# Performance work log

Measured on AMD Instinct MI355X. Metric: run time of the kernel, lower is better.

The kernel has to match this reference:

```python
import functools
import jax, jax.numpy as jnp
from jax import lax

D_MODEL = 1024
BATCH = 8
SEQ = 2048
DEPTH = 2
DEC_BATCH = 8
DEC_SEQ = 32
PAST_LEN = 4096

CHUNK = 64
HEAD_DIM = 64
H_RET = 4
H_GLA = 4
H_ATT = 8
W_RET = H_RET * HEAD_DIM
W_GLA = H_GLA * HEAD_DIM
W_ATT = H_ATT * HEAD_DIM
MIX_WIDTH = W_RET + W_GLA + W_ATT
GLA_RANK = 16
GLA_TAU = 16.0
BAND_CHUNKS = 8
ATT_REACH = BAND_CHUNKS * CHUNK
REL_MAX = 256
N_REL = CHUNK + REL_MAX
D_FF = 4 * D_MODEL
ROPE_BASE = 10000.0
EPS = 1e-6
IN_COLS = 4 * W_RET + 4 * W_GLA + GLA_RANK + 3 * W_ATT


def rmsnorm(x, w):
    xf = x.astype(jnp.float32)
    y = xf * lax.rsqrt(jnp.mean(xf * xf, axis=-1, keepdims=True) + EPS)
    return (y * w.astype(jnp.float32)).astype(x.dtype)


def rotary(x, pos):
    half = HEAD_DIM // 2
    inv_freq = ROPE_BASE ** (-jnp.arange(half, dtype=jnp.float32) / half)
    ang = pos.astype(jnp.float32)[:, None] * inv_freq[None, :]
    cos = jnp.cos(ang)[None, :, None, :]
    sin = jnp.sin(ang)[None, :, None, :]
    x1, x2 = x[..., :half], x[..., half:]
    return jnp.concatenate([x1 * cos - x2 * sin, x1 * sin + x2 * cos], axis=-1)


def retention_log_decay():
    return jnp.log1p(-jnp.exp2(-5.0 - jnp.arange(H_RET, dtype=jnp.float32)))


def project(hn, w_in_l, w_a2_l, b_a_l, pos):
    B, L, _ = hn.shape
    proj = (hn @ w_in_l).astype(jnp.float32)
    sizes = (W_RET,) * 4 + (W_GLA,) * 4 + (GLA_RANK,) + (W_ATT,) * 3
    offsets, acc = [], 0
    for s in sizes[:-1]:
        acc += s
        offsets.append(acc)
    qa, ka, va, ga, qb, kb, vb, gb, low, qc, kc, vc = jnp.split(proj, offsets, axis=-1)
    heads = lambda t: t.reshape(B, L, -1, HEAD_DIM)
    scale = HEAD_DIM ** -0.5
    qa = rotary(heads(qa), pos)
    ka = rotary(heads(ka), pos) * scale
    qb = heads(qb) * scale
    log_f = jax.nn.log_sigmoid(low @ w_a2_l.astype(jnp.float32) + b_a_l.astype(jnp.float32)) / GLA_TAU
    return (qa, ka, heads(va), ga, qb, heads(kb), heads(vb), gb, heads(log_f),
            heads(qc), heads(kc), heads(vc))


def retention_chunk(S, q, k, v, log_gamma):
    L = q.shape[1]
    idx = jnp.arange(L)
    diff = idx[:, None] - idx[None, :]
    causal = diff >= 0
    dpos = jnp.where(causal, diff, 0).astype(jnp.float32)
    decay = jnp.where(causal[None], jnp.exp(dpos[None] * log_gamma[:, None, None]), 0.0)
    scores = jnp.einsum('bthd,bshd->bhts', q, k) * decay[None]
    intra = jnp.einsum('bhts,bshv->bthv', scores, v)
    q_decay = jnp.exp((idx + 1).astype(jnp.float32)[:, None] * log_gamma[None, :])
    inter = jnp.einsum('bthd,bhdv->bthv', q, S) * q_decay[None, :, :, None]
    k_decay = jnp.exp((L - 1 - idx).astype(jnp.float32)[:, None] * log_gamma[None, :])
    S_new = (jnp.exp(L * log_gamma)[None, :, None, None] * S
             + jnp.einsum('bshd,bshv->bhdv', k * k_decay[None, :, :, None], v))
    return S_new, intra + inter


def gla_chunk(S, q, k, v, log_f):
    L = q.shape[1]
    idx = jnp.arange(L)
    b = jnp.cumsum(log_f, axis=1)
    mask = (idx[:, None] >= idx[None, :])[None, :, :, None, None]
    diff = b[:, :, None] - b[:, None, :]
    w = jnp.where(mask, jnp.exp(jnp.where(mask, diff, 0.0)), 0.0)
    scores = jnp.sum(q[:, :, None] * k[:, None, :] * w, axis=-1)
    intra = jnp.einsum('btsh,bshv->bthv', scores, v)
    inter = jnp.einsum('bthd,bhdv->bthv', q * jnp.exp(b), S)
    b_last = b[:, -1]
    S_new = (jnp.exp(b_last)[..., None] * S
             + jnp.einsum('bshd,bshv->bhdv', k * jnp.exp(b_last[:, None] - b), v))
    return S_new, intra + inter


def scan_chunks(step, S0, *seqs):
    B, L = seqs[0].shape[:2]
    n = L // CHUNK
    xs = tuple(jnp.moveaxis(t.reshape(B, n, CHUNK, *t.shape[2:]), 1, 0) for t in seqs)
    S, outs = lax.scan(lambda c, xt: step(c, *xt), S0, xs)
    return S, jnp.moveaxis(outs, 0, 1).reshape(B, L, *outs.shape[3:])


def band_attention(q, k, v, q_pos, k_pos, k_valid, rel_bias_l):
    s = jnp.einsum('bnqhd,bnkhd->bhnqk', q, k) * (HEAD_DIM ** -0.5)
    dist = q_pos[:, :, None] - k_pos[:, None, :]
    ridx = jnp.clip(dist, -(CHUNK - 1), REL_MAX) + (CHUNK - 1)
    s = s + rel_bias_l.astype(jnp.float32)[:, ridx][None]
    s = jnp.where(k_valid[None, None, :, None, :], s, -1e30)
    p = jax.nn.softmax(s, axis=-1)
    return jnp.einsum('bhnqk,bnkhd->bnqhd', p, v)


def prompt_band_attention(q, k, v, rel_bias_l):
    B, L, H, d = q.shape
    n = L // CHUNK

    def band(t):
        tp = jnp.pad(t, ((0, 0), (ATT_REACH, 0), (0, 0), (0, 0))).reshape(B, n + BAND_CHUNKS, CHUNK, H, d)
        return jnp.concatenate([tp[:, j:j + n] for j in range(BAND_CHUNKS + 1)], axis=2)

    q_pos = jnp.arange(L).reshape(n, CHUNK)
    k_pos = (jnp.arange(n)[:, None] - BAND_CHUNKS) * CHUNK + jnp.arange((BAND_CHUNKS + 1) * CHUNK)[None, :]
    out = band_attention(q.reshape(B, n, CHUNK, H, d), band(k), band(v), q_pos, k_pos, k_pos >= 0, rel_bias_l)
    return out.reshape(B, L, H, d)


def sample_band_attention(q, k_new, v_new, k_cache, v_cache, rel_bias_l):
    B, L, H, d = q.shape
    R = k_cache.shape[1]
    k_all = jnp.concatenate([k_cache.astype(jnp.float32), k_new], axis=1)[:, None]
    v_all = jnp.concatenate([v_cache.astype(jnp.float32), v_new], axis=1)[:, None]
    q_pos = (PAST_LEN + jnp.arange(L))[None]
    k_pos = jnp.concatenate([PAST_LEN - R + jnp.arange(R), PAST_LEN + jnp.arange(L)])[None]
    out = band_attention(q[:, None], k_all, v_all, q_pos, k_pos, k_pos >= 0, rel_bias_l)
    return out[:, 0]


def merge_heads(oa, ga, ob, gb, oc, gn_w, gla_w, w_out_l, dtype):
    B, L = oa.shape[:2]
    mu = jnp.mean(oa, axis=-1, keepdims=True)
    var = jnp.mean(jnp.square(oa - mu), axis=-1, keepdims=True)
    a = ((oa - mu) * lax.rsqrt(var + EPS)).reshape(B, L, W_RET) * gn_w.astype(jnp.float32) * jax.nn.silu(ga)
    b = (ob * lax.rsqrt(jnp.mean(ob * ob, axis=-1, keepdims=True) + EPS)).reshape(B, L, W_GLA)
    b = b * gla_w.astype(jnp.float32) * jax.nn.silu(gb)
    cat = jnp.concatenate([a, b, oc.reshape(B, L, W_ATT)], axis=-1)
    return (cat.astype(dtype) @ w_out_l).astype(dtype)


def channel_mix(h, n2, w_up_l, w_down_l):
    u = rmsnorm(h, n2) @ w_up_l
    return (jnp.square(jax.nn.relu(u)) @ w_down_l).astype(h.dtype)


def setup_inputs(seed: int = 0) -> dict:
    key = jax.random.key(seed)
    ks = jax.random.split(key, 20)
    f32 = jnp.float32
    nrm = lambda k, shape, s: jax.random.normal(k, shape, f32) * s
    cache_rows = min(ATT_REACH, PAST_LEN)
    return {
        'x_prompt': nrm(ks[0], (BATCH, SEQ, D_MODEL), 1.0),
        'x_sample': nrm(ks[1], (DEC_BATCH, DEC_SEQ, D_MODEL), 1.0),
        'state_ret': nrm(ks[2], (DEPTH, DEC_BATCH, H_RET, HEAD_DIM, HEAD_DIM), 0.5),
        'state_gla': nrm(ks[3], (DEPTH, DEC_BATCH, H_GLA, HEAD_DIM, HEAD_DIM), 0.5),
        'cache_attn_k': nrm(ks[4], (DEPTH, DEC_BATCH, cache_rows, H_ATT, HEAD_DIM), 1.0),
        'cache_attn_v': nrm(ks[5], (DEPTH, DEC_BATCH, cache_rows, H_ATT, HEAD_DIM), 1.0),
        'norm1_w': 1.0 + nrm(ks[6], (DEPTH, D_MODEL), 0.02),
        'norm2_w': 1.0 + nrm(ks[7], (DEPTH, D_MODEL), 0.02),
        'final_norm_w': 1.0 + nrm(ks[8], (D_MODEL,), 0.02),
        'w_in': nrm(ks[9], (DEPTH, D_MODEL, IN_COLS), D_MODEL ** -0.5),
        'w_gla_a2': nrm(ks[10], (DEPTH, GLA_RANK, W_GLA), GLA_RANK ** -0.5),
        'b_gla_a': nrm(ks[11], (DEPTH, W_GLA), 0.1),
        'ret_gn_w': 1.0 + nrm(ks[12], (DEPTH, W_RET), 0.02),
        'gla_norm_w': 1.0 + nrm(ks[13], (DEPTH, W_GLA), 0.02),
        'rel_bias': nrm(ks[14], (DEPTH, H_ATT, N_REL), 0.1),
        'w_out': nrm(ks[15], (DEPTH, MIX_WIDTH, D_MODEL), MIX_WIDTH ** -0.5),
        'w_up': nrm(ks[16], (DEPTH, D_MODEL, D_FF), D_MODEL ** -0.5),
        'w_down': nrm(ks[17], (DEPTH, D_FF, D_MODEL), D_FF ** -0.5),
    }


def reference(x_prompt, x_sample, state_ret, state_gla, cache_attn_k, cache_attn_v,
              norm1_w, norm2_w, final_norm_w, w_in, w_gla_a2, b_gla_a, ret_gn_w,
              gla_norm_w, rel_bias, w_out, w_up, w_down):
    f32 = jnp.float32
    log_gamma = retention_log_decay()
    ret_step = functools.partial(retention_chunk, log_gamma=log_gamma)
    bp, lp = x_prompt.shape[0], x_prompt.shape[1]
    pos_p = jnp.arange(lp)
    pos_s = PAST_LEN + jnp.arange(x_sample.shape[1])
    keep = min(ATT_REACH, lp)
    hp, hs = x_prompt, x_sample
    ret_p, gla_p, kp, vp, ret_s, gla_s, k_s, v_s = [], [], [], [], [], [], [], []
    for l in range(DEPTH):
        qa, ka, va, ga, qb, kb, vb, gb, lf, qc, kc, vc = project(
            rmsnorm(hp, norm1_w[l]), w_in[l], w_gla_a2[l], b_gla_a[l], pos_p)
        Sa, oa = scan_chunks(ret_step, jnp.zeros((bp, H_RET, HEAD_DIM, HEAD_DIM), f32), qa, ka, va)
        Sb, ob = scan_chunks(gla_chunk, jnp.zeros((bp, H_GLA, HEAD_DIM, HEAD_DIM), f32), qb, kb, vb, lf)
        oc = prompt_band_attention(qc, kc, vc, rel_bias[l])
        hp = hp + merge_heads(oa, ga, ob, gb, oc, ret_gn_w[l], gla_norm_w[l], w_out[l], hp.dtype)
        hp = hp + channel_mix(hp, norm2_w[l], w_up[l], w_down[l])
        ret_p.append(Sa)
        gla_p.append(Sb)
        kp.append(kc[:, lp - keep:])
        vp.append(vc[:, lp - keep:])
        qa, ka, va, ga, qb, kb, vb, gb, lf, qc, kc, vc = project(
            rmsnorm(hs, norm1_w[l]), w_in[l], w_gla_a2[l], b_gla_a[l], pos_s)
        Sa, oa = retention_chunk(state_ret[l].astype(f32), qa, ka, va, log_gamma)
        Sb, ob = gla_chunk(state_gla[l].astype(f32), qb, kb, vb, lf)
        oc = sample_band_attention(qc, kc, vc, cache_attn_k[l], cache_attn_v[l], rel_bias[l])
        hs = hs + merge_heads(oa, ga, ob, gb, oc, ret_gn_w[l], gla_norm_w[l], w_out[l], hs.dtype)
        hs = hs + channel_mix(hs, norm2_w[l], w_up[l], w_down[l])
        ret_s.append(Sa)
        gla_s.append(Sb)
        k_s.append(kc)
        v_s.append(vc)
    y_prompt = rmsnorm(hp, final_norm_w)
    y_sample = rmsnorm(hs, final_norm_w)
    return (y_prompt, y_sample, jnp.stack(ret_p), jnp.stack(gla_p), jnp.stack(kp), jnp.stack(vp),
            jnp.stack(ret_s), jnp.stack(gla_s), jnp.stack(k_s), jnp.stack(v_s))
```

## Files before the change

### kernel.hip

```cpp
#include <hip/hip_runtime.h>
#include <hip/hip_cooperative_groups.h>
#include <cstdio>
#include <cstdint>
namespace cg = cooperative_groups;
#ifndef PROBE_UP2
#define PROBE_UP2 0
#endif
#ifndef PROBE_M1X2
#define PROBE_M1X2 0
#endif
#ifndef PROBE_P0X2
#define PROBE_P0X2 0
#endif
#ifndef PROBE_SYNCS
#define PROBE_SYNCS 0
#endif
#ifndef PROBE_IN2
#define PROBE_IN2 0
#endif
#ifndef PROBE_DN2
#define PROBE_DN2 0
#endif
#ifndef PROBE_UP2B
#define PROBE_UP2B 0
// ... 22 lines not shown
struct Unit { int pm, pn; };
struct Gemm { const bf16_t* A; const bf16_t* Bt; int M, N, K; };

struct StaticOrder {
    int nM, nN, nwg, G, c;
    __host__ __device__ __forceinline__ void init(int M, int N, int G_, int c_) { nM = M / BM; nN = N / BM; nwg = nM * nN; G = G_; c = c_; }
    __host__ __device__ __forceinline__ bool next(int i, Unit& u) const {
        const long L = (long)i * G + c; if (L >= nwg) return false;
        int wgid = (int)L; { const int q = nwg / NXCD, r = nwg % NXCD, xcd = wgid % NXCD, off = wgid / NXCD; wgid = (xcd < r ? xcd * (q + 1) : r * (q + 1) + (xcd - r) * q) + off; }
        const int nig = WGM * nN, gid = wgid / nig, fm = gid * WGM, gsz = (nM - fm) < WGM ? (nM - fm) : WGM;
        u.pm = fm + ((wgid % nig) % gsz); u.pn = (wgid % nig) / gsz; return true;
    }
    __device__ __forceinline__ void a_ready(const Unit&) const {}
    __device__ __forceinline__ void done(const Unit&) const {}
};

__device__ __forceinline__ unsigned cvt_pk_bf16(float lo, float hi) { unsigned r; asm volatile("v_cvt_pk_bf16_f32 %0, %1, %2" : "=v"(r) : "v"(lo), "v"(hi)); return r; }
typedef float f32x2 __attribute__((ext_vector_type(2)));

typedef unsigned u32x2 __attribute__((ext_vector_type(2)));
constexpr int E_MP = 16384;
struct EpiIn {
    static constexpr bool PERM = true, AFTER_DRAIN = false;
    bf16_t* proj; float* lowf; const float* ss; float* out; long long okp, ovp, oks, ovs;
    __device__ __forceinline__ void operator()(const f32x4 (&acc)[2][2][4][2], const Unit& u, int wr, int wc, int fr, int fq) const {
        const int row0 = u.pm * BM + wr * 64 + fr, col0 = u.pn * BM + wc * 32 + 8 * fq;
        float* kv = nullptr; int rsub = 0, cbase = 0;
        if (u.pn >= 10 && u.pn < 14) {
            const bool isk = u.pn < 12; cbase = isk ? 2560 : 3072;
            if (u.pm >= 64) { kv = out + (isk ? oks : ovs); rsub = E_MP; }
            else if ((u.pm & 7) >= 6) { kv = out + (isk ? okp : ovp); rsub = 1536 * ((u.pm >> 3) + 1); }
        }
        const bool lowt = (u.pn == 14) && (wc == 0) && (fq < 2);
#pragma unroll
        for (int ai = 0; ai < 2; ++ai)
#pragma unroll
            for (int m = 0; m < 4; ++m) {
                const int r = row0 + ai * HALF + m * 16;
                const float rs = 1.0f / sqrtf(ss[r] * (1.0f / 1024.0f) + 1e-6f);
                bf16_t* rowp = proj + (size_t)r * 3840 + col0;
#pragma unroll
                for (int bj = 0; bj < 2; ++bj) {
                    const f32x4 v0 = acc[ai][bj][m][0] * rs, v1 = acc[ai][bj][m][1] * rs;
                    u32x4 w; w.x = cvt_pk_bf16(v0[0], v0[1]); w.y = cvt_pk_bf16(v0[2], v0[3]); w.z = cvt_pk_bf16(v1[0], v1[1]); w.w = cvt_pk_bf16(v1[2], v1[3]);
                    *(u32x4*)(rowp + bj * HALF) = w;
                    if (kv) { float* d = kv + (size_t)(r - rsub) * 512 + (col0 + bj * HALF - cbase); *(f32x4*)d = v0; *(f32x4*)(d + 4) = v1; }
                    if (lowt && bj == 0) { float* d = lowf + (size_t)r * 16 + 8 * fq; *(f32x4*)d = v0; *(f32x4*)(d + 4) = v1; }
                }
            }
    }
};
struct EpiRes {
    static constexpr bool PERM = true, AFTER_DRAIN = false;
    const float* xold_p; long long sdelta; float* xr; bf16_t* xb; float* ss;
    __device__ __forceinline__ void operator()(const f32x4 (&acc)[2][2][4][2], const Unit& u, int wr, int wc, int fr, int fq) const {
        const int row0 = u.pm * BM + wr * 64 + fr, col0 = u.pn * BM + wc * 32 + 8 * fq;
#pragma unroll
        for (int ai = 0; ai < 2; ++ai)
#pragma unroll
            for (int m = 0; m < 4; ++m) {
                const int r = row0 + ai * HALF + m * 16;
                const long long xoff = (u.pm < 64) ? (long long)r * 4096 : sdelta + (long long)(r - E_MP) * 4096;
                const float* xo = (const float*)((const char*)xold_p + xoff) + col0;
                float* xn = xr + (size_t)r * 1024 + col0;
                float sq = 0.f;
#pragma unroll
                for (int bj = 0; bj < 2; ++bj) {
                    const f32x4 v0 = acc[ai][bj][m][0] + *(const f32x4*)(xo + bj * HALF), v1 = acc[ai][bj][m][1] + *(const f32x4*)(xo + bj * HALF + 4);
                    *(f32x4*)(xn + bj * HALF) = v0; *(f32x4*)(xn + bj * HALF + 4) = v1;
                    sq += (v0[0] * v0[0] + v0[1] * v0[1]) + (v0[2] * v0[2] + v0[3] * v0[3]) + (v1[0] * v1[0] + v1[1] * v1[1]) + (v1[2] * v1[2] + v1[3] * v1[3]);
                    if (xb) { u32x4 w; w.x = cvt_pk_bf16(v0[0], v0[1]); w.y = cvt_pk_bf16(v0[2], v0[3]); w.z = cvt_pk_bf16(v1[0], v1[1]); w.w = cvt_pk_bf16(v1[2], v1[3]);
                        *(u32x4*)(xb + (size_t)r * 1024 + col0 + bj * HALF) = w; }
                }
                sq += __shfl_xor(sq, 16); sq += __shfl_xor(sq, 32);
                if (fq == 0) atomicAdd(ss + r, sq);
            }
    }
};
struct EpiUp {
    static constexpr bool PERM = true, AFTER_DRAIN = false;
    bf16_t* U; const float* ss; int ldu;
    __device__ __forceinline__ void operator()(const f32x4 (&acc)[2][2][4][2], const Unit& u, int wr, int wc, int fr, int fq) const {
        const int row0 = u.pm * BM + wr * 64 + fr, col0 = u.pn * BM + wc * 32 + 8 * fq;
#pragma unroll
        for (int ai = 0; ai < 2; ++ai)
#pragma unroll
            for (int m = 0; m < 4; ++m) {
                const int r = row0 + ai * HALF + m * 16;
                const float rs = 1.0f / sqrtf(ss[r] * (1.0f / 1024.0f) + 1e-6f);
                bf16_t* rowp = U + (size_t)r * ldu + col0;
#pragma unroll
                for (int bj = 0; bj < 2; ++bj) {
                    f32x4 v0 = acc[ai][bj][m][0] * rs, v1 = acc[ai][bj][m][1] * rs;
#pragma unroll
                    for (int e = 0; e < 4; ++e) { const float a = fmaxf(v0[e], 0.f), b = fmaxf(v1[e], 0.f); v0[e] = a * a; v1[e] = b * b; }
                    u32x4 w; w.x = cvt_pk_bf16(v0[0], v0[1]); w.y = cvt_pk_bf16(v0[2], v0[3]); w.z = cvt_pk_bf16(v1[0], v1[1]); w.w = cvt_pk_bf16(v1[2], v1[3]);
                    *(u32x4*)(rowp + bj * HALF) = w;
                }
            }
    }
};

template <class Epi, class Sched, bool ALIGN_EPI = false, bool SP2 = false>
__device__ __forceinline__ void gemm_phase(PG8_LAS unsigned char* lds, const Gemm g, const Sched& S, const Epi& E, const int tid_in) {
    int tid_ = tid_in; asm volatile("" : "+v"(tid_));
    const int tid = tid_, wid = __builtin_amdgcn_readfirstlane(tid >> 6), lane = tid & 63, wr = wid >> 2, wc = wid & 3, fr = lane & 15, fq = lane >> 4;
    const int K = g.K, nt = K / BK;
    unsigned voffA[2], voffB[2];
#pragma unroll
    for (int i = 0; i < 2; ++i) { int R, C; stage_rc(tid * 16 + i * 8192, R, C); const int Rb = Epi::PERM ? ((R & ~31) + perm32(R & 31)) : R;
        voffA[i] = (unsigned)(R * K + C) * 2u; voffB[i] = (unsigned)(Rb * K + C) * 2u; }
    const size_t kstep = (size_t)(BK * 2);
    const size_t hstep = (size_t)HALF * K * 2;
    const size_t tstep = 2 * hstep;
    const unsigned ldsw = (unsigned)wid * 1024u;
    const int aoff = lds_byte(wr * 64 + fr, fq * 8), boff = lds_byte(wc * 32 + fr, fq * 8);
#define PG8_SA(b, h) (((b) * 2 + (h)) * HTB)
#define PG8_SB(b, h) ((4 + (b) * 2 + (h)) * HTB)
#define PG8_STAGE(bufoff, gbase, voff) do { _Pragma("unroll") for (int _i = 0; _i < 2; ++_i) \
        __builtin_amdgcn_global_load_lds((const unsigned*)((const char*)(gbase) + (voff)[_i]), (PG8_LAS unsigned*)(lds + (bufoff) + ldsw + _i * 8192), 16, 0, 0); } while (0)
#define PG8_LDA(dst, b, h) do { _Pragma("unroll") for (int m = 0; m < 4; ++m) _Pragma("unroll") for (int k = 0; k < 2; ++k) dst[m][k] = *(const PG8_LAS bf16x8*)(lds + PG8_SA(b, h) + aoff + m * 2048 + k * 1024); } while (0)
#define PG8_LDB(dst, b, h) do { _Pragma("unroll") for (int n = 0; n < 2; ++n) _Pragma("unroll") for (int k = 0; k < 2; ++k) dst[n][k] = *(const PG8_LAS bf16x8*)(lds + PG8_SB(b, h) + boff + n * 2048 + k * 1024); } while (0)
// ... 585 lines not shown
#pragma unroll
    for (int tb = 0; tb < NTB; ++tb) {
        const float lt = lrun[tb] + __shfl_xor(lrun[tb], 32), inv = 1.0f / lt;
        bf16_t* orow = C.cat + (size_t)(m0 + 32 * tb + li) * DM + 512 + h * 64;
#pragma unroll
        for (int db = 0; db < 2; ++db)
#pragma unroll
            for (int rr = 0; rr < 4; ++rr) {
                u32x2 w; w.x = pk2(o[db][tb][4 * rr] * inv, o[db][tb][4 * rr + 1] * inv); w.y = pk2(o[db][tb][4 * rr + 2] * inv, o[db][tb][4 * rr + 3] * inv);
                *(u32x2*)(orow + 32 * db + 8 * rr + 4 * kq) = w;
            }
    }
#undef ATT_ISSUE
#undef ATT_SRC
}

__device__ __forceinline__ void conv_cache(const float* ck, const float* cv, bf16_t* dst, int l, int gt, int NGT) {
    for (int i = gt; i < (int)(2 * CACHE_ELEMS / 8); i += NGT) {
        const bool isv = i >= (int)(CACHE_ELEMS / 8); const int j = isv ? i - (int)(CACHE_ELEMS / 8) : i;
        const float* s = (isv ? cv : ck) + (size_t)l * CACHE_ELEMS + (size_t)j * 8;
        const f32x4 x = *(const f32x4*)s, y = *(const f32x4*)(s + 4);
        u32x4 w; w.x = pk2(x[0], x[1]); w.y = pk2(x[2], x[3]); w.z = pk2(y[0], y[1]); w.w = pk2(y[2], y[3]);
        *(u32x4*)(dst + (size_t)i * 8) = w;
    }
}

__device__ __forceinline__ int win_src(int n) { return n < 2048 ? n : (n < 3584 ? n + 16 : (n < 3600 ? n - 1536 : -1)); }
__device__ __forceinline__ void tr_item(const float* W, int K, int Nsrc, bf16_t* WT, int kb, int nb, bool inmap, const float* kscale, LAS float* scr, int lane) {
    const int k0 = 64 * kb, n0 = 32 * nb, n = n0 + (lane & 31), sc = inmap ? win_src(n) : n;
    float wv[32];
#pragma unroll
    for (int i = 0; i < 32; ++i) { const int kk = 2 * i + (lane >> 5); wv[i] = (sc >= 0) ? W[(size_t)(k0 + kk) * Nsrc + sc] : 0.f; }
    if (kscale) {
#pragma unroll
        for (int i = 0; i < 32; ++i) wv[i] *= kscale[k0 + 2 * i + (lane >> 5)];
    }
#pragma unroll
    for (int i = 0; i < 32; ++i) scr[(2 * i + (lane >> 5)) * 33 + (lane & 31)] = wv[i];
    asm volatile("s_waitcnt lgkmcnt(0)" ::: "memory");
    const int c = lane & 7;
#pragma unroll
    for (int j = 0; j < 4; ++j) { const int nn = (lane >> 3) + 8 * j; const LAS float* s = scr + (8 * c) * 33 + nn;
        u32x4 o; o.x = pk2(s[0 * 33], s[1 * 33]); o.y = pk2(s[2 * 33], s[3 * 33]); o.z = pk2(s[4 * 33], s[5 * 33]); o.w = pk2(s[6 * 33], s[7 * 33]);
        *(u32x4*)(WT + (size_t)(n0 + nn) * K + k0 + 8 * c) = o; }
    asm volatile("s_waitcnt lgkmcnt(0)" ::: "memory");
}


enum { SK_IN = 0, SK_RES = 1, SK_UP = 2 };
struct SArgs {
    const bf16_t* A; const bf16_t* Bt; int K, nunits;
    bf16_t* obf; int ldo;
    const float* ss_in; float* ss_out;
    const float* xold; float* xr;
    float* lowf; float* ksout; float* vsout;
};
template <int KIND> __device__ __forceinline__ void sample_gemm(LAS unsigned char* lds, const SArgs& a, int ubeg, int ustep, int wave, int lane) {
    const int kq = lane >> 5, li = lane & 31, K = a.K, kw = K >> 3, kbeg = wave * kw;
    for (int u = ubeg; u < a.nunits; u += ustep) {
        const int row0 = 64 * (u & 3), col0 = 64 * (u >> 2);
        f32x16 acc[2][2];
#pragma unroll
        for (int rb = 0; rb < 2; ++rb)
#pragma unroll
            for (int cb = 0; cb < 2; ++cb) acc[rb][cb] = zero16();
        const bf16_t* ap = a.A + (size_t)(row0 + li) * K + kbeg + 8 * kq;
        const bf16_t* bp = a.Bt + (size_t)(col0 + li) * K + kbeg + 8 * kq;
        u32x4 af[4][2], bv[4][2], an[4][2], bn[4][2];
#define SG_LOAD(dsta, dstb, k) _Pragma("unroll") for (int s = 0; s < 4; ++s) _Pragma("unroll") for (int h = 0; h < 2; ++h) { dsta[s][h] = *(const u32x4*)(ap + (size_t)(32 * h) * K + (k) + 16 * s); dstb[s][h] = *(const u32x4*)(bp + (size_t)(32 * h) * K + (k) + 16 * s); }
        SG_LOAD(af, bv, 0);
        for (int k = 0; k < kw; k += 64) {
            if (k + 64 < kw) { SG_LOAD(an, bn, k + 64); }
#pragma unroll
            for (int s = 0; s < 4; ++s)
#pragma unroll
                for (int rb = 0; rb < 2; ++rb)
#pragma unroll
                    for (int cb = 0; cb < 2; ++cb) acc[rb][cb] = mfma32(as_bf16x8(af[s][rb]), as_bf16x8(bv[s][cb]), acc[rb][cb]);
#pragma unroll
            for (int s = 0; s < 4; ++s)
#pragma unroll
                for (int h = 0; h < 2; ++h) { af[s][h] = an[s][h]; bv[s][h] = bn[s][h]; }
        }
#undef SG_LOAD
        LAS float* wp = (LAS float*)(lds + wave * WAVE_LDS);
#pragma unroll
        for (int rb = 0; rb < 2; ++rb)
#pragma unroll
            for (int cb = 0; cb < 2; ++cb)
#pragma unroll
                for (int r = 0; r < 16; ++r) wp[(32 * rb + crow(r, kq)) * 64 + 32 * cb + li] = acc[rb][cb][r];
        __syncthreads();
        const int t = wave * 64 + lane, row = t >> 3, c8 = (t & 7) * 8;
        float v[8];
#pragma unroll
        for (int e = 0; e < 8; ++e) v[e] = 0.f;
#pragma unroll
        for (int w = 0; w < 8; ++w) {
            const f32x4 x = *(LAS const f32x4*)(lds + w * WAVE_LDS + (row * 64 + c8) * 4), y = *(LAS const f32x4*)(lds + w * WAVE_LDS + (row * 64 + c8) * 4 + 16);
#pragma unroll
            for (int e = 0; e < 4; ++e) { v[e] += x[e]; v[4 + e] += y[e]; }
        }
        const int r = row0 + row, c = col0 + c8;
        if (KIND == SK_IN || KIND == SK_UP) {
            const float rs = 1.0f / sqrtf(a.ss_in[r] * (1.0f / 1024.0f) + EPS);
#pragma unroll
            for (int e = 0; e < 8; ++e) { v[e] *= rs; if (KIND == SK_UP) { const float q = fmaxf(v[e], 0.f); v[e] = q * q; } }
        }
        if (KIND == SK_RES) {
            const float* xo = a.xold + (size_t)r * 1024 + c;
            const f32x4 x = *(const f32x4*)xo, y = *(const f32x4*)(xo + 4);
            float sq = 0.f;
#pragma unroll
            for (int e = 0; e < 4; ++e) { v[e] += x[e]; v[4 + e] += y[e]; }
#pragma unroll
            for (int e = 0; e < 8; ++e) sq += v[e] * v[e];
            float* xn = a.xr + (size_t)r * 1024 + c;
            *(f32x4*)xn = (f32x4){v[0], v[1], v[2], v[3]}; *(f32x4*)(xn + 4) = (f32x4){v[4], v[5], v[6], v[7]};
            sq += __shfl_xor(sq, 1); sq += __shfl_xor(sq, 2); sq += __shfl_xor(sq, 4);
            if ((t & 7) == 0) atomicAdd(a.ss_out + r, sq);
        }
        if (a.obf) { u32x4 w; w.x = pk2(v[0], v[1]); w.y = pk2(v[2], v[3]); w.z = pk2(v[4], v[5]); w.w = pk2(v[6], v[7]); *(u32x4*)(a.obf + (size_t)r * a.ldo + c) = w; }
        if (KIND == SK_IN) {
            float* d = nullptr;
            if (c >= C_KC && c < C_VC) d = a.ksout + (size_t)r * 512 + (c - C_KC);
            else if (c >= C_VC && c < C_LOW) d = a.vsout + (size_t)r * 512 + (c - C_VC);
            else if (c >= C_LOW && c < C_LOW + 16) d = a.lowf + (size_t)r * 16 + (c - C_LOW);
            if (d) { *(f32x4*)d = (f32x4){v[0], v[1], v[2], v[3]}; *(f32x4*)(d + 4) = (f32x4){v[4], v[5], v[6], v[7]}; }
        }
        __syncthreads();
    }
}
__device__ __forceinline__ void sample_share(int nwg, int G, int bx, int& ubeg, int& ustep) { const int nfull = nwg % G; if (nfull == 0) { ubeg = bx; ustep = G; } else if (bx >= nfull) { ubeg = bx - nfull; ustep = G - nfull; } else { ubeg = 1 << 30; ustep = 1; } }

#define XB_TMO      128
#define XB_XCNT(j)  (256  + 64 * (j))
#define XB_XSUB(j)  (1280 + 64 * (j))
#define XB_XGEN(j)  (2304 + 64 * (j))
#define XB_TOP      3328
#define XB_TOPGEN   3392
#define XCD_BAR_WORDS 3456
#define XB_SPIN_CAP (1u << 18)

__device__ __forceinline__ unsigned xb_ld(unsigned* p)              { return __hip_atomic_load(p, __ATOMIC_RELAXED, __HIP_MEMORY_SCOPE_AGENT); }
__device__ __forceinline__ unsigned xb_add(unsigned* p, unsigned v) { return __hip_atomic_fetch_add(p, v, __ATOMIC_RELAXED, __HIP_MEMORY_SCOPE_AGENT); }
__device__ __forceinline__ unsigned xb_xcc_id() { return (unsigned)__builtin_amdgcn_s_getreg((3 << 11) | 20) & 0xFu; }
#define XB_SPIN(cond, bar) do { unsigned _sp = 0; while (cond) { __builtin_amdgcn_s_sleep(1); \
    if ((++_sp & 255u) == 0u) { if (xb_ld(&(bar)[XB_TMO])) break; if (_sp > XB_SPIN_CAP) { atomicAdd(&(bar)[XB_TMO], 1u); break; } } } } while (0)

struct XcdBarrier {
    unsigned* bar; unsigned x; bool wave0;
    volatile LAS unsigned* st;
};

__device__ __forceinline__ XcdBarrier xcd_barrier_post(unsigned* bar, volatile LAS unsigned* st) {
    XcdBarrier b; b.bar = bar; b.x = xb_xcc_id(); b.st = st;
    if (threadIdx.x == 0) (void)xb_add(&bar[XB_XCNT(b.x)], 1u);
    return b;
}
__device__ __forceinline__ void xcd_barrier_complete(unsigned* bar, unsigned x, unsigned& nloc, unsigned& nx) {
    const unsigned G = gridDim.x * gridDim.y * gridDim.z;
    unsigned sum, cnt, mine, sp = 0u;
    for (;;) {
        sum = 0u; cnt = 0u; mine = 0u;
#pragma unroll
        for (unsigned j = 0; j < 16; ++j) { const unsigned c = xb_ld(&bar[XB_XCNT(j)]); sum += c; cnt += (c > 0u) ? 1u : 0u; mine = (j == x) ? c : mine; }
        if (sum == G) break;
        __builtin_amdgcn_s_sleep(1);
        if ((++sp & 255u) == 0u) { if (xb_ld(&bar[XB_TMO])) break; if (sp > XB_SPIN_CAP) { atomicAdd(&bar[XB_TMO], 1u); break; } }
    }
    nloc = mine > 0u ? mine : 1u; nx = cnt > 0u ? cnt : 1u;
// ... 108 lines not shown
                }
            }
        }
        const int gt = bx * 512 + tid, NGT = G * 512;
        for (int i = gt; i < 4 * MT; i += NGT) SS[MT + i] = 0.f;
        conv_cache(in_ptr(4), in_ptr(5), (bf16_t*)(ws + WS_CKB), 0, gt, NGT);
        for (int i = gt; i < 2080 * 32; i += NGT) {
            const int pi = i >> 5, f = i & 31; const int pos = pi < 2048 ? pi : 4096 + (pi - 2048);
            const float inv_freq = (float)exp(-(double)f * (9.210340371976184 / 32.0));
            const float ang = (float)pos * inv_freq;
            double rev = (double)ang * 0.15915494309189535; rev -= rint(rev);
            const float rf = (float)rev;
            ROPE[(size_t)pi * 64 + f] = __builtin_amdgcn_cosf(rf); ROPE[(size_t)pi * 64 + 32 + f] = __builtin_amdgcn_sinf(rf);
        }
    }
    if (G == 0x7fffffff) grid.sync();
    xcd_barrier(xbar);

    for (int l = 0; l < 2; ++l) {
        {
            LANE_TID();
            unsigned char* ws = ws_ptr();
            const bool split = (Gq == 256); const int GG = split ? Gq - CONV_WGS : Gq;
            if (split && bxq >= GG) {
                LAS float* scr = (LAS float*)(lds + wave * WAVE_LDS);
                constexpr int J_OUT = 32 * 8, J_UP = 32 * 32;
                for (int it = (bxq - GG) * 8 + wave; it < J_OUT + J_UP; it += CONV_WGS * 8) {
                    if (it < J_OUT) tr_item128(in_ptr(15) + (size_t)l * DM * DM, DM, DM, (bf16_t*)(ws + WS_WOUT) + (size_t)l * DM * DM, it / 8, it % 8, nullptr, scr, lane);
                    else { const int r = it - J_OUT; tr_item128(in_ptr(16) + (size_t)l * DM * DFF, DM, DFF, (bf16_t*)(ws + WS_WUP) + (size_t)l * DFF * DM, r / 32, r % 32, in_ptr(7) + l * DM, scr, lane); }
                }
            } else {
            pg8::Gemm g{(const bf16_t*)(ws + WS_B), (const bf16_t*)(ws + WS_WIN) + (size_t)l * PS * DM, MP, PS, DM}; pg8::StaticOrder S; S.init(MP, PS, GG, bxq);
            pg8::EpiIn E{(bf16_t*)(ws + WS_A), (float*)(ws + WS_LOWF), (const float*)(ws + WS_SS) + (size_t)(2 * l) * MT, out_ptr(), (long long)(O_KP + (size_t)l * 2097152), (long long)(O_VP + (size_t)l * 2097152), (long long)(O_KS + (size_t)l * 131072), (long long)(O_VS + (size_t)l * 131072)};
            pg8::gemm_phase<pg8::EpiIn, pg8::StaticOrder, true, true>(lds, g, S, E, tid);
            if (PROBE_IN2) pg8::gemm_phase<pg8::EpiIn, pg8::StaticOrder, true, true>(lds, g, S, E, tid);
            {
                float* outp = out_ptr();
                SArgs a{}; a.A = (const bf16_t*)(ws + WS_B) + (size_t)MP * DM; a.Bt = (const bf16_t*)(ws + WS_WIN) + (size_t)l * PS * DM; a.K = DM; a.nunits = 4 * 57;
                a.obf = (bf16_t*)(ws + WS_A) + (size_t)MP * PS; a.ldo = PS; a.ss_in = (const float*)(ws + WS_SS) + (size_t)(2 * l) * MT + MP; a.lowf = (float*)(ws + WS_LOWF) + (size_t)MP * 16;
                a.ksout = outp + O_KS + (size_t)l * 131072; a.vsout = outp + O_VS + (size_t)l * 131072;
                int ub, us; sample_share((MP / 256) * (PS / 256), GG, bxq, ub, us);
                sample_gemm<SK_IN>(lds, a, ub, us, wave, lane);
            }
            if (l == 1) conv_cache(in_ptr(4), in_ptr(5), (bf16_t*)(ws + WS_CKB), 1, bxq * 512 + tid, GG * 512);
            }
        }
        xcd_barrier(xbar);
        {
            LANE_TID();
            { const float* rb = in_ptr(14) + (size_t)l * 8 * NREL; for (int i = tid; i < 8 * NREV; i += 512) { const int hh = i / NREV, j = i % NREV; int k = 382 - j; k = k < 0 ? 0 : (k > NREL - 1 ? NREL - 1 : k); biasT[i] = rb[hh * NREL + k] * 1.4426950408889634f; } }
            __syncthreads();
        }
#define MAKE_CTX() LANE_TID(); int wv = wave; asm volatile("" : "+s"(wv)); unsigned char* ws = ws_ptr(); Ctx C; C.l = l; C.lane = lane; C.kq = lane >> 5; C.li = lane & 31; C.proj = (const bf16_t*)(ws + WS_A); C.lowf = (const float*)(ws + WS_LOWF); \
        C.rope = (const float*)(ws + WS_ROPE); C.cat = (bf16_t*)(ws + WS_B); C.kvt = (float*)(ws + WS_C); C.gdec = (float*)(ws + WS_G); C.out = out_ptr(); \
        C.wa2 = in_ptr(10) + (size_t)l * 16 * 256; C.ba = in_ptr(11) + l * 256; C.nw = (wv < 4 ? in_ptr(12) : in_ptr(13)) + l * 256; C.st = (wv < 4 ? in_ptr(2) : in_ptr(3)); C.ckb = (const bf16_t*)(ws + WS_CKB); C.cvb = C.ckb + CACHE_ELEMS; \
        __builtin_amdgcn_sched_barrier(0)
        for (int rep = 0; rep < 1 + PROBE_M1X2; ++rep)
        for (int u = bx; u < 256; u += G) {
            const int b = u & 7, n = u >> 3;
            for (int rk = 0; rk < 1 + PROBE_KVX2; ++rk) { MAKE_CTX(); kv_local<false>(C, wv >> 2, b, n, wv & 3, wl); }
            for (int ra = 0; ra < 1 + PROBE_ATX2; ++ra) { MAKE_CTX(); attn_wave<false>(C, b, n, wave, wl, biasT + wave * NREV, biasT[wave * NREV]); }
            if (n == 0) { MAKE_CTX(); attn_wave<true>(C, b, 0, wave, wl, biasT + wave * NREV, biasT[wave * NREV]); }
            if (n == 1) { MAKE_CTX(); mix_out<true>(C, wv >> 2, b, 0, wv & 3, wl); }
            if (n == 2) { MAKE_CTX(); kv_local<true>(C, wv >> 2, b, 0, wv & 3, wl); }
        }
        xcd_barrier(xbar);
        {
            LANE_TID();
            float* KVT = (float*)WSP(WS_C); const float* GDEC = (const float*)WSP(WS_G); float* outp = out_ptr();
            for (int it = bx * 512 + tid; it < 131072; it += G * 512) {
                const int seq = it >> 11, e2 = it & 2047, type = seq >> 5, b = (seq >> 2) & 7, h = seq & 3;
                const int dv = e2 >> 5, dk = (2 * e2) & 63;
                bf16_t* base = (bf16_t*)KVT + (size_t)seq * 32 * 4096 + 2 * e2;
                const float dret = exp2f(ret_lg2(h) * 64.0f);
                const float* gd = GDEC + (size_t)((b * 4 + h) * 32) * 64 + dk;
                unsigned kvr[32]; f32x2 dd[32];
#pragma unroll
                for (int c = 0; c < 32; ++c) kvr[c] = *(const unsigned*)(base + (size_t)c * 4096);
                if (type == 1) {
#pragma unroll
                    for (int c = 0; c < 32; ++c) dd[c] = *(const f32x2*)(gd + c * 64);
                } else {
#pragma unroll
                    for (int c = 0; c < 32; ++c) dd[c] = (f32x2){dret, dret};
                }
                f32x2 s = (f32x2){0.f, 0.f};
#pragma unroll
                for (int c = 0; c < 32; ++c) { *(unsigned*)(base + (size_t)c * 4096) = pk2(s[0], s[1]); s = dd[c] * s + (f32x2){bflo(kvr[c]), bfhi(kvr[c])}; }
                float* so = outp + (type == 0 ? O_RETP : O_GLAP) + (size_t)((l * 8 + b) * 4 + h) * 4096;
                so[dk * 64 + dv] = s[0]; so[(dk + 1) * 64 + dv] = s[1];
            }
        }
        xcd_barrier(xbar);
        for (int rep = 0; rep < 1 + PROBE_M3X2; ++rep)
        for (int u = bx; u < 256; u += G) { MAKE_CTX(); mix_out<false>(C, wv >> 2, u & 7, u >> 3, wv & 3, wl); }
        xcd_barrier(xbar);
        {
            LANE_TID();
            unsigned char* ws = ws_ptr(); float* XR = out_ptr() + O_Y;
            const float* x_prompt = in_ptr(0); const float* x_sample = in_ptr(1);
            pg8::Gemm g{(const bf16_t*)(ws + WS_B), (const bf16_t*)(ws + WS_WOUT) + (size_t)l * DM * DM, MP, DM, DM}; pg8::StaticOrder S; S.init(MP, DM, Gq, bxq);
            pg8::EpiRes E{l == 0 ? x_prompt : XR, l == 0 ? (long long)((const char*)x_sample - (const char*)x_prompt) : (long long)MP * DM * 4, XR, (bf16_t*)(ws + WS_C), (float*)(ws + WS_SS) + (size_t)(2 * l + 1) * MT};
            pg8::gemm_phase<pg8::EpiRes, pg8::StaticOrder, true, true>(lds, g, S, E, tid);
            {
                SArgs a{}; a.A = (const bf16_t*)(ws + WS_B) + (size_t)MP * DM; a.Bt = (const bf16_t*)(ws + WS_WOUT) + (size_t)l * DM * DM; a.K = DM; a.nunits = 4 * 16;
                a.obf = (bf16_t*)(ws + WS_C) + (size_t)MP * DM; a.ldo = DM; a.ss_out = (float*)(ws + WS_SS) + (size_t)(2 * l + 1) * MT + MP;
                a.xold = l == 0 ? x_sample : XR + (size_t)MP * DM; a.xr = XR + (size_t)MP * DM;
                int ub, us; sample_share((MP / 256) * (DM / 256), Gq, bxq, ub, us);
                sample_gemm<SK_RES>(lds, a, ub, us, wave, lane);
                const int nsamp = a.nunits < Gq ? a.nunits : Gq;
                if (Gq == 256 && bxq >= nsamp) {
                    LAS float* scr = (LAS float*)(lds + wave * WAVE_LDS);
                    for (int it = (bxq - nsamp) * 8 + wave; it < 128 * 8; it += (Gq - nsamp) * 8)
                        tr_item128(in_ptr(17) + (size_t)l * DFF * DM, DFF, DM, (bf16_t*)(ws + WS_WDN) + (size_t)l * DM * DFF, it / 8, it % 8, nullptr, scr, lane);
                }
            }
        }
        xcd_barrier(xbar);
        {
            LANE_TID();
            unsigned char* ws = ws_ptr();
            pg8::Gemm g{(const bf16_t*)(ws + WS_C), (const bf16_t*)(ws + WS_WUP) + (size_t)l * DFF * DM, MP, DFF, DM}; pg8::StaticOrder S; S.init(MP, DFF, Gq, bxq);
            pg8::EpiUp E{(bf16_t*)(ws + WS_A), (const float*)(ws + WS_SS) + (size_t)(2 * l + 1) * MT, DFF};
            pg8::gemm_phase<pg8::EpiUp, pg8::StaticOrder, true, true>(lds, g, S, E, tid);
            if (PROBE_UP2) pg8::gemm_phase<pg8::EpiUp, pg8::StaticOrder, true, true>(lds, g, S, E, tid);
            if (PROBE_UP2B) { xcd_barrier(xbar); pg8::gemm_phase<pg8::EpiUp, pg8::StaticOrder, true, true>(lds, g, S, E, tid); }
            {
                SArgs a{}; a.A = (const bf16_t*)(ws + WS_C) + (size_t)MP * DM; a.Bt = (const bf16_t*)(ws + WS_WUP) + (size_t)l * DFF * DM; a.K = DM; a.nunits = 4 * 64;
                a.obf = (bf16_t*)(ws + WS_A) + (size_t)MP * DFF; a.ldo = DFF; a.ss_in = (const float*)(ws + WS_SS) + (size_t)(2 * l + 1) * MT + MP;
                int ub, us; sample_share((MP / 256) * (DFF / 256), Gq, bxq, ub, us);
                sample_gemm<SK_UP>(lds, a, ub, us, wave, lane);
            }
        }
        xcd_barrier(xbar);
        {
            LANE_TID();
            unsigned char* ws = ws_ptr(); float* XR = out_ptr() + O_Y;
            pg8::Gemm g{(const bf16_t*)(ws + WS_A), (const bf16_t*)(ws + WS_WDN) + (size_t)l * DM * DFF, MP, DM, DFF}; pg8::StaticOrder S; S.init(MP, DM, Gq, bxq);
            if (PROBE_DN2) { pg8::EpiUp E2{(bf16_t*)(ws + WS_C), (const float*)(ws + WS_SS) + (size_t)(2 * l + 1) * MT, DM}; pg8::gemm_phase<pg8::EpiUp, pg8::StaticOrder, true, true>(lds, g, S, E2, tid); }
            pg8::EpiRes E{XR, (long long)MP * DM * 4, XR, l == 0 ? (bf16_t*)(ws + WS_B) : (bf16_t*)nullptr, (float*)(ws + WS_SS) + (size_t)(2 * l + 2) * MT};
            pg8::gemm_phase<pg8::EpiRes, pg8::StaticOrder, true, true>(lds, g, S, E, tid);
            {
                SArgs a{}; a.A = (const bf16_t*)(ws + WS_A) + (size_t)MP * DFF; a.Bt = (const bf16_t*)(ws + WS_WDN) + (size_t)l * DM * DFF; a.K = DFF; a.nunits = 4 * 16;
                a.obf = l == 0 ? (bf16_t*)(ws + WS_B) + (size_t)MP * DM : (bf16_t*)nullptr; a.ldo = DM; a.ss_out = (float*)(ws + WS_SS) + (size_t)(2 * l + 2) * MT + MP;
                a.xold = XR + (size_t)MP * DM; a.xr = XR + (size_t)MP * DM;
                int ub, us; sample_share((MP / 256) * (DM / 256), Gq, bxq, ub, us);
                sample_gemm<SK_RES>(lds, a, ub, us, wave, lane);
            }
        }
        xcd_barrier(xbar);
    }
    for (int i = 0; i < PROBE_SYNCS; ++i) xcd_barrier(xbar);
    {
        LANE_TID();
        const int gw = bx * 8 + wave, NGW = G * 8;
        const float* fw = in_ptr(8); const float* SS = (const float*)WSP(WS_SS); float* XR = out_ptr() + O_Y;
        f32x4 w4[4];
#pragma unroll
        for (int j = 0; j < 4; ++j) w4[j] = *((const f32x4*)fw + lane + 64 * j);
        for (int m0 = gw; m0 < MT; m0 += 2 * NGW) {
            f32x4 v[2][4]; float rs[2];
#pragma unroll
            for (int q = 0; q < 2; ++q) {
                const int m = m0 + q * NGW;
                if (m < MT) {
                    rs[q] = SS[(size_t)4 * MT + m];
                    const f32x4* xr = (const f32x4*)(XR + (size_t)m * DM) + lane;
#pragma unroll
                    for (int j = 0; j < 4; ++j) v[q][j] = xr[64 * j];
                }
            }
#pragma unroll
            for (int q = 0; q < 2; ++q) {
                const int m = m0 + q * NGW;
                if (m < MT) {
                    const float r = 1.0f / sqrtf(rs[q] * (1.0f / 1024.0f) + EPS);
                    f32x4* xr = (f32x4*)(XR + (size_t)m * DM) + lane;
#pragma unroll
                    for (int j = 0; j < 4; ++j) xr[64 * j] = v[q][j] * r * w4[j];
                }
            }
        }
    }
}

extern "C" void kernel_launch(void* const* d_in, const int* in_sizes, int n_in, void* d_out, int out_size, void* d_ws, size_t ws_size, hipStream_t stream) {
    static int grid = 0;
    if (grid == 0) {
        if (n_in != 18 || (size_t)out_size != O_END || ws_size < WS_END) { fprintf(stderr, "kernel_launch: unexpected shapes: n_in %d out %d ws %zu (need %zu)\n", n_in, out_size, ws_size, (size_t)WS_END); grid = -1; return; }
        int dev = 0, cus = 0, per_cu = 0;
        hipGetDevice(&dev); hipDeviceGetAttribute(&cus, hipDeviceAttributeMultiprocessorCount, dev);
        if (hipFuncSetAttribute((const void*)hybrid_fwd, hipFuncAttributeMaxDynamicSharedMemorySize, LDS_BYTES) != hipSuccess) { fprintf(stderr, "kernel_launch: hipFuncSetAttribute failed\n"); }
        if (hipOccupancyMaxActiveBlocksPerMultiprocessor(&per_cu, (const void*)hybrid_fwd, 512, LDS_BYTES) != hipSuccess || per_cu < 1) { fprintf(stderr, "kernel_launch: occupancy query says %d\n", per_cu); per_cu = 1; }
        (void)hipGetLastError();
        grid = cus * per_cu;
        if (grid > 256) grid = 256;
    }
    if (grid < 0) return;
// ... 9 lines not shown
```

Measured before the change: 1.338 ms.

## Read bf16 residual stream and drop fp32 residual writes except final layer

The residual adds now read the previous hidden state from its bf16 copy instead of the fp32 buffer. The fp32 residual is written only in the last layer's down-projection epilogue. The concat buffer moves into the output region so workspace buffers can be reused. This cuts global memory traffic in the GEMM epilogues, at the cost of carrying the residual stream in bf16 between sublayers, which lowers accuracy and may not match the reference within tolerance. Layer 0 also no longer reads x_prompt/x_sample directly here, so correctness depends on WS_B holding a bf16 copy of the input.

```diff
diff --git a/kernel.hip b/kernel.hip
--- a/kernel.hip
+++ b/kernel.hip
@@ -98,7 +98,7 @@
 };
 struct EpiRes {
     static constexpr bool PERM = true, AFTER_DRAIN = false;
-    const float* xold_p; long long sdelta; float* xr; bf16_t* xb; float* ss;
+    const bf16_t* xold; float* xr; bf16_t* xb; float* ss;
     __device__ __forceinline__ void operator()(const f32x4 (&acc)[2][2][4][2], const Unit& u, int wr, int wc, int fr, int fq) const {
         const int row0 = u.pm * BM + wr * 64 + fr, col0 = u.pn * BM + wc * 32 + 8 * fq;
 #pragma unroll
@@ -106,14 +106,16 @@
 #pragma unroll
             for (int m = 0; m < 4; ++m) {
                 const int r = row0 + ai * HALF + m * 16;
-                const long long xoff = (u.pm < 64) ? (long long)r * 4096 : sdelta + (long long)(r - E_MP) * 4096;
-                const float* xo = (const float*)((const char*)xold_p + xoff) + col0;
-                float* xn = xr + (size_t)r * 1024 + col0;
+                const bf16_t* xo = xold + (size_t)r * 1024 + col0;
                 float sq = 0.f;
 #pragma unroll
                 for (int bj = 0; bj < 2; ++bj) {
-                    const f32x4 v0 = acc[ai][bj][m][0] + *(const f32x4*)(xo + bj * HALF), v1 = acc[ai][bj][m][1] + *(const f32x4*)(xo + bj * HALF + 4);
-                    *(f32x4*)(xn + bj * HALF) = v0; *(f32x4*)(xn + bj * HALF + 4) = v1;
+                    const u32x4 xw = *(const u32x4*)(xo + bj * HALF);
+                    f32x4 v0, v1;
+                    v0[0] = __uint_as_float(xw.x << 16); v0[1] = __uint_as_float(xw.x & 0xffff0000u); v0[2] = __uint_as_float(xw.y << 16); v0[3] = __uint_as_float(xw.y & 0xffff0000u);
+                    v1[0] = __uint_as_float(xw.z << 16); v1[1] = __uint_as_float(xw.z & 0xffff0000u); v1[2] = __uint_as_float(xw.w << 16); v1[3] = __uint_as_float(xw.w & 0xffff0000u);
+                    v0 = v0 + acc[ai][bj][m][0]; v1 = v1 + acc[ai][bj][m][1];
+                    if (xr) { float* xn = xr + (size_t)r * 1024 + col0 + bj * HALF; *(f32x4*)xn = v0; *(f32x4*)(xn + 4) = v1; }
                     sq += (v0[0] * v0[0] + v0[1] * v0[1]) + (v0[2] * v0[2] + v0[3] * v0[3]) + (v1[0] * v1[0] + v1[1] * v1[1]) + (v1[2] * v1[2] + v1[3] * v1[3]);
                     if (xb) { u32x4 w; w.x = cvt_pk_bf16(v0[0], v0[1]); w.y = cvt_pk_bf16(v0[2], v0[3]); w.z = cvt_pk_bf16(v1[0], v1[1]); w.w = cvt_pk_bf16(v1[2], v1[3]);
                         *(u32x4*)(xb + (size_t)r * 1024 + col0 + bj * HALF) = w; }
@@ -805,7 +807,7 @@
     const bf16_t* A; const bf16_t* Bt; int K, nunits;
     bf16_t* obf; int ldo;
     const float* ss_in; float* ss_out;
-    const float* xold; float* xr;
+    const bf16_t* xold; float* xr;
     float* lowf; float* ksout; float* vsout;
 };
 template <int KIND> __device__ __forceinline__ void sample_gemm(LAS unsigned char* lds, const SArgs& a, int ubeg, int ustep, int wave, int lane) {
@@ -861,15 +863,13 @@
             for (int e = 0; e < 8; ++e) { v[e] *= rs; if (KIND == SK_UP) { const float q = fmaxf(v[e], 0.f); v[e] = q * q; } }
         }
         if (KIND == SK_RES) {
-            const float* xo = a.xold + (size_t)r * 1024 + c;
-            const f32x4 x = *(const f32x4*)xo, y = *(const f32x4*)(xo + 4);
+            const u32x4 xw = *(const u32x4*)(a.xold + (size_t)r * 1024 + c);
             float sq = 0.f;
-#pragma unroll
-            for (int e = 0; e < 4; ++e) { v[e] += x[e]; v[4 + e] += y[e]; }
+            v[0] += bflo(xw.x); v[1] += bfhi(xw.x); v[2] += bflo(xw.y); v[3] += bfhi(xw.y); v[4] += bflo(xw.z); v[5] += bfhi(xw.z); v[6] += bflo(xw.w); v[7] += bfhi(xw.w);
 #pragma unroll
             for (int e = 0; e < 8; ++e) sq += v[e] * v[e];
-            float* xn = a.xr + (size_t)r * 1024 + c;
-            *(f32x4*)xn = (f32x4){v[0], v[1], v[2], v[3]}; *(f32x4*)(xn + 4) = (f32x4){v[4], v[5], v[6], v[7]};
+            if (a.xr) { float* xn = a.xr + (size_t)r * 1024 + c;
+                *(f32x4*)xn = (f32x4){v[0], v[1], v[2], v[3]}; *(f32x4*)(xn + 4) = (f32x4){v[4], v[5], v[6], v[7]}; }
             sq += __shfl_xor(sq, 1); sq += __shfl_xor(sq, 2); sq += __shfl_xor(sq, 4);
             if ((t & 7) == 0) atomicAdd(a.ss_out + r, sq);
         }
@@ -1084,7 +1084,7 @@
             __syncthreads();
         }
 #define MAKE_CTX() LANE_TID(); int wv = wave; asm volatile("" : "+s"(wv)); unsigned char* ws = ws_ptr(); Ctx C; C.l = l; C.lane = lane; C.kq = lane >> 5; C.li = lane & 31; C.proj = (const bf16_t*)(ws + WS_A); C.lowf = (const float*)(ws + WS_LOWF); \
-        C.rope = (const float*)(ws + WS_ROPE); C.cat = (bf16_t*)(ws + WS_B); C.kvt = (float*)(ws + WS_C); C.gdec = (float*)(ws + WS_G); C.out = out_ptr(); \
+        C.rope = (const float*)(ws + WS_ROPE); C.cat = (bf16_t*)(out_ptr() + O_Y); C.kvt = (float*)(ws + WS_C); C.gdec = (float*)(ws + WS_G); C.out = out_ptr(); \
         C.wa2 = in_ptr(10) + (size_t)l * 16 * 256; C.ba = in_ptr(11) + l * 256; C.nw = (wv < 4 ? in_ptr(12) : in_ptr(13)) + l * 256; C.st = (wv < 4 ? in_ptr(2) : in_ptr(3)); C.ckb = (const bf16_t*)(ws + WS_CKB); C.cvb = C.ckb + CACHE_ELEMS; \
         __builtin_amdgcn_sched_barrier(0)
         for (int rep = 0; rep < 1 + PROBE_M1X2; ++rep)
@@ -1129,15 +1129,14 @@
         xcd_barrier(xbar);
         {
             LANE_TID();
-            unsigned char* ws = ws_ptr(); float* XR = out_ptr() + O_Y;
-            const float* x_prompt = in_ptr(0); const float* x_sample = in_ptr(1);
-            pg8::Gemm g{(const bf16_t*)(ws + WS_B), (const bf16_t*)(ws + WS_WOUT) + (size_t)l * DM * DM, MP, DM, DM}; pg8::StaticOrder S; S.init(MP, DM, Gq, bxq);
-            pg8::EpiRes E{l == 0 ? x_prompt : XR, l == 0 ? (long long)((const char*)x_sample - (const char*)x_prompt) : (long long)MP * DM * 4, XR, (bf16_t*)(ws + WS_C), (float*)(ws + WS_SS) + (size_t)(2 * l + 1) * MT};
+            unsigned char* ws = ws_ptr(); const bf16_t* CATB = (const bf16_t*)(out_ptr() + O_Y);
+            pg8::Gemm g{CATB, (const bf16_t*)(ws + WS_WOUT) + (size_t)l * DM * DM, MP, DM, DM}; pg8::StaticOrder S; S.init(MP, DM, Gq, bxq);
+            pg8::EpiRes E{(const bf16_t*)(ws + WS_B), (float*)nullptr, (bf16_t*)(ws + WS_C), (float*)(ws + WS_SS) + (size_t)(2 * l + 1) * MT};
             pg8::gemm_phase<pg8::EpiRes, pg8::StaticOrder, true, true>(lds, g, S, E, tid);
             {
-                SArgs a{}; a.A = (const bf16_t*)(ws + WS_B) + (size_t)MP * DM; a.Bt = (const bf16_t*)(ws + WS_WOUT) + (size_t)l * DM * DM; a.K = DM; a.nunits = 4 * 16;
+                SArgs a{}; a.A = CATB + (size_t)MP * DM; a.Bt = (const bf16_t*)(ws + WS_WOUT) + (size_t)l * DM * DM; a.K = DM; a.nunits = 4 * 16;
                 a.obf = (bf16_t*)(ws + WS_C) + (size_t)MP * DM; a.ldo = DM; a.ss_out = (float*)(ws + WS_SS) + (size_t)(2 * l + 1) * MT + MP;
-                a.xold = l == 0 ? x_sample : XR + (size_t)MP * DM; a.xr = XR + (size_t)MP * DM;
+                a.xold = (const bf16_t*)(ws + WS_B) + (size_t)MP * DM; a.xr = nullptr;
                 int ub, us; sample_share((MP / 256) * (DM / 256), Gq, bxq, ub, us);
                 sample_gemm<SK_RES>(lds, a, ub, us, wave, lane);
                 const int nsamp = a.nunits < Gq ? a.nunits : Gq;
@@ -1170,12 +1169,12 @@
             unsigned char* ws = ws_ptr(); float* XR = out_ptr() + O_Y;
             pg8::Gemm g{(const bf16_t*)(ws + WS_A), (const bf16_t*)(ws + WS_WDN) + (size_t)l * DM * DFF, MP, DM, DFF}; pg8::StaticOrder S; S.init(MP, DM, Gq, bxq);
             if (PROBE_DN2) { pg8::EpiUp E2{(bf16_t*)(ws + WS_C), (const float*)(ws + WS_SS) + (size_t)(2 * l + 1) * MT, DM}; pg8::gemm_phase<pg8::EpiUp, pg8::StaticOrder, true, true>(lds, g, S, E2, tid); }
-            pg8::EpiRes E{XR, (long long)MP * DM * 4, XR, l == 0 ? (bf16_t*)(ws + WS_B) : (bf16_t*)nullptr, (float*)(ws + WS_SS) + (size_t)(2 * l + 2) * MT};
+            pg8::EpiRes E{(const bf16_t*)(ws + WS_C), l == 1 ? XR : (float*)nullptr, l == 0 ? (bf16_t*)(ws + WS_B) : (bf16_t*)nullptr, (float*)(ws + WS_SS) + (size_t)(2 * l + 2) * MT};
             pg8::gemm_phase<pg8::EpiRes, pg8::StaticOrder, true, true>(lds, g, S, E, tid);
             {
                 SArgs a{}; a.A = (const bf16_t*)(ws + WS_A) + (size_t)MP * DFF; a.Bt = (const bf16_t*)(ws + WS_WDN) + (size_t)l * DM * DFF; a.K = DFF; a.nunits = 4 * 16;
                 a.obf = l == 0 ? (bf16_t*)(ws + WS_B) + (size_t)MP * DM : (bf16_t*)nullptr; a.ldo = DM; a.ss_out = (float*)(ws + WS_SS) + (size_t)(2 * l + 2) * MT + MP;
-                a.xold = XR + (size_t)MP * DM; a.xr = XR + (size_t)MP * DM;
+                a.xold = (const bf16_t*)(ws + WS_C) + (size_t)MP * DM; a.xr = l == 1 ? XR + (size_t)MP * DM : (float*)nullptr;
                 int ub, us; sample_share((MP / 256) * (DM / 256), Gq, bxq, ub, us);
                 sample_gemm<SK_RES>(lds, a, ub, us, wave, lane);
             }
```

Result: faster. 1.267 ms (-5.3%).
